# Optimization experiments

Hardware: AMD Instinct MI355X
Metric: run time of the kernel (lower is better)

Reference implementation:

```python
import math
import jax, jax.numpy as jnp
from jax import lax

D_MODEL = 1024
BATCH = 2
SEQ = 8192
DEPTH = 2

CHUNK = 64
Q_BLOCK = 128
ROPE_THETA = 500000.0
EPS = 1e-6

GLA_HEADS = 4
GLA_KEY_DIM = D_MODEL // 2
GLA_VAL_DIM = D_MODEL
GLA_DK = GLA_KEY_DIM // GLA_HEADS
GLA_DV = GLA_VAL_DIM // GLA_HEADS
GLA_LOW_RANK = 16
GLA_GATE_NORMALIZER = 16.0

SSM_D_INNER = 2 * D_MODEL
SSM_HEAD_DIM = 64
SSM_HEADS = SSM_D_INNER // SSM_HEAD_DIM
SSM_GROUPS = 4
SSM_HEADS_PER_GROUP = SSM_HEADS // SSM_GROUPS
SSM_STATE = 128
SSM_CONV_W = 4
SSM_BC_WIDTH = SSM_GROUPS * SSM_STATE
SSM_CONV_DIM = SSM_D_INNER + 2 * SSM_BC_WIDTH

DIFF_HEADS = 8
DIFF_HEAD_DIM = 64
DIFF_V_DIM = 2 * DIFF_HEAD_DIM
DIFF_QK_WIDTH = DIFF_HEADS * 2 * DIFF_HEAD_DIM
DIFF_V_WIDTH = DIFF_HEADS * DIFF_V_DIM
ROT_DIM = DIFF_HEAD_DIM // 4
DIFF_SUBLN_EPS = 1e-5

N_BRANCHES = 3
D_FF = 4 * D_MODEL

IN_SPLITS = (GLA_KEY_DIM, GLA_KEY_DIM, GLA_VAL_DIM, GLA_LOW_RANK, GLA_VAL_DIM,
             SSM_D_INNER, SSM_CONV_DIM, SSM_HEADS,
             DIFF_QK_WIDTH, DIFF_QK_WIDTH, DIFF_V_WIDTH,
             N_BRANCHES * D_MODEL)
IN_COLS = (GLA_KEY_DIM + GLA_KEY_DIM + GLA_VAL_DIM + GLA_LOW_RANK + GLA_VAL_DIM
           + SSM_D_INNER + SSM_CONV_DIM + SSM_HEADS
           + DIFF_QK_WIDTH + DIFF_QK_WIDTH + DIFF_V_WIDTH + N_BRANCHES * D_MODEL)


F32 = jnp.float32


def _rms(x, eps=EPS):
    xf = x.astype(F32)
    return xf * lax.rsqrt(jnp.mean(xf * xf, axis=-1, keepdims=True) + eps)


def rmsnorm(x, g):
    return (_rms(x) * g.astype(F32)).astype(x.dtype)


def _split_points():
    pts = []
    acc = 0
    for s in IN_SPLITS[:-1]:
        acc += s
        pts.append(acc)
    return pts


def segsum(t):
    T = t.shape[-1]
    tr = jnp.broadcast_to(t[..., :, None], t.shape + (T,))
    strict = jnp.tril(jnp.ones((T, T), bool), -1)
    cs = jnp.cumsum(jnp.where(strict, tr, 0.0), axis=-2)
    return jnp.where(jnp.tril(jnp.ones((T, T), bool)), cs, -jnp.inf)


def gla_mixer(q, k, v, gk_low, g_out, w_gk2, b_gk, norm_g):
    bsz, s_len, _ = q.shape
    nc = s_len // CHUNK
    gk = jax.nn.log_sigmoid(gk_low.astype(F32) @ w_gk2.astype(F32) + b_gk.astype(F32)) / GLA_GATE_NORMALIZER

    def to_chunks(t, d):
        return t.astype(F32).reshape(bsz, nc, CHUNK, GLA_HEADS, d).transpose(1, 0, 3, 2, 4)

    qc = to_chunks(q, GLA_DK) * (GLA_DK ** -0.5)
    kc = to_chunks(k, GLA_DK)
    vc = to_chunks(v, GLA_DV)
    bc = jnp.cumsum(to_chunks(gk, GLA_DK), axis=-2)
    causal = jnp.tril(jnp.ones((CHUNK, CHUNK), bool))

    def step(state, inp):
        qi, ki, vi, bi = inp
        o_inter = jnp.einsum('bhcd,bhde->bhce', qi * jnp.exp(bi), state)
        rel = bi[:, :, :, None, :] - bi[:, :, None, :, :]
        decay = jnp.exp(jnp.where(causal[:, :, None], rel, -jnp.inf))
        scores = jnp.einsum('bhid,bhjd,bhijd->bhij', qi, ki, decay)
        o = o_inter + jnp.einsum('bhij,bhje->bhie', scores, vi)
        b_last = bi[:, :, -1:, :]
        state = state * jnp.exp(b_last)[:, :, 0, :, None] + jnp.einsum(
            'bhcd,bhce->bhde', ki * jnp.exp(b_last - bi), vi)
        return state, o

    s0 = jnp.zeros((bsz, GLA_HEADS, GLA_DK, GLA_DV), F32)
    _, o = lax.scan(step, s0, (qc, kc, vc, bc))
    o = o.transpose(1, 0, 3, 2, 4).reshape(bsz, s_len, GLA_HEADS, GLA_DV)
    g = g_out.astype(F32).reshape(bsz, s_len, GLA_HEADS, GLA_DV)
    o = _rms(o) * norm_g.astype(F32) * jax.nn.silu(g)
    return o.reshape(bsz, s_len, GLA_VAL_DIM).astype(q.dtype)


def ssd_mixer(z, xbc, dt_raw, conv_w, conv_b, dt_bias, a_log, d_skip, norm_g):
    bsz, s_len, _ = z.shape
    nc = s_len // CHUNK
    G, R, P, N = SSM_GROUPS, SSM_HEADS_PER_GROUP, SSM_HEAD_DIM, SSM_STATE
    xp = jnp.pad(xbc.astype(F32), ((0, 0), (SSM_CONV_W - 1, 0), (0, 0)))
    conv = conv_b.astype(F32)
    for i in range(SSM_CONV_W):
        conv = conv + xp[:, i:i + s_len, :] * conv_w[i].astype(F32)
    xbc = jax.nn.silu(conv)
    xs = xbc[..., :SSM_D_INNER]
    bm = xbc[..., SSM_D_INNER:SSM_D_INNER + SSM_BC_WIDTH]
    cm = xbc[..., SSM_D_INNER + SSM_BC_WIDTH:]
    dt = jax.nn.softplus(dt_raw.astype(F32) + dt_bias.astype(F32))
    a = -jnp.exp(a_log.astype(F32))

    x_c = xs.reshape(bsz, nc, CHUNK, G, R, P)
    dtc = dt.reshape(bsz, nc, CHUNK, G, R)
    xdt = x_c * dtc[..., None]
    bc = bm.reshape(bsz, nc, CHUNK, G, N)
    cc = cm.reshape(bsz, nc, CHUNK, G, N)
    da = (dtc * a.reshape(G, R)).transpose(0, 3, 4, 1, 2)
    a_cum = jnp.cumsum(da, axis=-1)

    lmat = jnp.exp(segsum(da))
    y_diag = jnp.einsum('bclgn,bcsgn,bgrcls,bcsgrp->bclgrp', cc, bc, lmat, xdt)
    decay_states = jnp.exp(a_cum[..., -1:] - a_cum)
    states = jnp.einsum('bclgn,bgrcl,bclgrp->bcgrpn', bc, decay_states, xdt)
    states = jnp.concatenate([jnp.zeros_like(states[:, :1]), states], axis=1)
    chunk_decay = jnp.exp(segsum(jnp.pad(a_cum[..., -1], ((0, 0), (0, 0), (0, 0), (1, 0)))))
    states = jnp.einsum('bgrzc,bcgrpn->bzgrpn', chunk_decay, states)[:, :-1]
    y_off = jnp.einsum('bclgn,bcgrpn,bgrcl->bclgrp', cc, states, jnp.exp(a_cum))
    y = y_diag + y_off + x_c * d_skip.astype(F32).reshape(G, R)[:, :, None]
    y = y.reshape(bsz, s_len, SSM_D_INNER) * jax.nn.silu(z.astype(F32))
    y = _rms(y.reshape(bsz, s_len, G, SSM_D_INNER // G)).reshape(bsz, s_len, SSM_D_INNER)
    return (y * norm_g.astype(F32)).astype(z.dtype)


def partial_rope(t, cos, sin):
    half = ROT_DIM // 2
    t1 = t[..., :half]
    t2 = t[..., half:ROT_DIM]
    return jnp.concatenate([t1 * cos - t2 * sin, t2 * cos + t1 * sin, t[..., ROT_DIM:]], axis=-1)


def diff_mixer(q, k, v, positions, lq1, lk1, lq2, lk2, norm_g, lambda_init):
    bsz, s_len, _ = q.shape
    nb = s_len // Q_BLOCK
    q = q.astype(F32).reshape(bsz, s_len, DIFF_HEADS, 2, DIFF_HEAD_DIM)
    k = k.astype(F32).reshape(bsz, s_len, DIFF_HEADS, 2, DIFF_HEAD_DIM)
    v = v.astype(F32).reshape(bsz, s_len, DIFF_HEADS, DIFF_V_DIM)
    inv_freq = ROPE_THETA ** (-jnp.arange(0, ROT_DIM, 2, dtype=F32) / ROT_DIM)
    ang = positions.astype(F32)[..., None] * inv_freq
    cos = jnp.cos(ang)[:, :, None, None, :]
    sin = jnp.sin(ang)[:, :, None, None, :]
    q = partial_rope(q, cos, sin)
    k = partial_rope(k, cos, sin)
    lam = (jnp.exp(jnp.sum(lq1.astype(F32) * lk1.astype(F32)))
           - jnp.exp(jnp.sum(lq2.astype(F32) * lk2.astype(F32))) + lambda_init)

    qb = q.reshape(bsz, nb, Q_BLOCK, DIFF_HEADS, 2, DIFF_HEAD_DIM).transpose(1, 0, 3, 4, 2, 5)
    kt = k.transpose(0, 2, 3, 1, 4)
    vt = v.transpose(0, 2, 1, 3)
    key_chunk = jnp.arange(s_len) // CHUNK
    scale = DIFF_HEAD_DIM ** -0.5

    def attend(args):
        q_blk, blk = args
        q_chunk = (blk * Q_BLOCK + jnp.arange(Q_BLOCK)) // CHUNK
        allowed = key_chunk[None, :] <= q_chunk[:, None]
        s = jnp.einsum('bhtqd,bhtkd->bhtqk', q_blk, kt) * scale
        p = jax.nn.softmax(jnp.where(allowed, s, -jnp.inf), axis=-1)
        w = p[:, :, 0] - lam * p[:, :, 1]
        return jnp.einsum('bhqk,bhkd->bhqd', w, vt)

    o = lax.map(attend, (qb, jnp.arange(nb)))
    o = o.transpose(1, 0, 3, 2, 4).reshape(bsz, s_len, DIFF_HEADS, DIFF_V_DIM)
    o = _rms(o, DIFF_SUBLN_EPS) * norm_g.astype(F32) * (1.0 - lambda_init)
    return o.reshape(bsz, s_len, DIFF_V_WIDTH).astype(positions.dtype if False else jnp.result_type(norm_g))


def setup_inputs(seed: int = 0) -> dict:
    key = jax.random.key(seed)
    ks = jax.random.split(key, 32)

    def nrm(k, shape, scale):
        return jax.random.normal(k, shape, F32) * scale

    x = jax.random.normal(ks[0], (BATCH, SEQ, D_MODEL), F32)
    offset = jax.random.randint(ks[1], (BATCH,), 0, 4096, dtype=jnp.int32)
    positions = offset[:, None] + jnp.arange(SEQ, dtype=jnp.int32)[None, :]
    dt = jnp.exp(jax.random.uniform(ks[10], (DEPTH, SSM_HEADS), F32, math.log(1e-3), math.log(1e-1)))
    return {
        'x': x,
        'positions': positions,
        'norm_mix_g': 1.0 + nrm(ks[2], (DEPTH, D_MODEL), 0.01),
        'w_in': nrm(ks[3], (DEPTH, D_MODEL, IN_COLS), D_MODEL ** -0.5),
        'b_gate': nrm(ks[4], (DEPTH, N_BRANCHES * D_MODEL), 0.01),
        'gla_w_gk2': nrm(ks[5], (DEPTH, GLA_LOW_RANK, GLA_KEY_DIM), GLA_LOW_RANK ** -0.5),
        'gla_b_gk': nrm(ks[6], (DEPTH, GLA_KEY_DIM), 0.01),
        'gla_norm_g': 1.0 + nrm(ks[7], (DEPTH, GLA_DV), 0.01),
        'ssm_conv_w': nrm(ks[8], (DEPTH, SSM_CONV_W, SSM_CONV_DIM), SSM_CONV_W ** -0.5),
        'ssm_conv_b': nrm(ks[9], (DEPTH, SSM_CONV_DIM), 0.01),
        'ssm_dt_bias': dt + jnp.log(-jnp.expm1(-dt)),
        'ssm_a_log': jnp.log(jax.random.uniform(ks[11], (DEPTH, SSM_HEADS), F32, 1.0, 16.0)),
        'ssm_d': 1.0 + nrm(ks[12], (DEPTH, SSM_HEADS), 0.01),
        'ssm_norm_g': 1.0 + nrm(ks[13], (DEPTH, SSM_D_INNER), 0.01),
        'diff_lq1': nrm(ks[14], (DEPTH, DIFF_HEAD_DIM), 0.1),
        'diff_lk1': nrm(ks[15], (DEPTH, DIFF_HEAD_DIM), 0.1),
        'diff_lq2': nrm(ks[16], (DEPTH, DIFF_HEAD_DIM), 0.1),
        'diff_lk2': nrm(ks[17], (DEPTH, DIFF_HEAD_DIM), 0.1),
        'diff_norm_g': 1.0 + nrm(ks[18], (DEPTH, DIFF_V_DIM), 0.01),
        'w_br_gla': nrm(ks[19], (DEPTH, GLA_VAL_DIM, D_MODEL), GLA_VAL_DIM ** -0.5),
        'w_br_ssm': nrm(ks[20], (DEPTH, SSM_D_INNER, D_MODEL), SSM_D_INNER ** -0.5),
        'w_br_diff': nrm(ks[21], (DEPTH, DIFF_V_WIDTH, D_MODEL), DIFF_V_WIDTH ** -0.5),
        'w_out': nrm(ks[22], (DEPTH, D_MODEL, D_MODEL), D_MODEL ** -0.5),
        'norm_mlp_g': 1.0 + nrm(ks[23], (DEPTH, D_MODEL), 0.01),
        'w_mlp_up': nrm(ks[24], (DEPTH, D_MODEL, D_FF), D_MODEL ** -0.5),
        'w_mlp_down': nrm(ks[25], (DEPTH, D_FF, D_MODEL), D_FF ** -0.5),
        'norm_final_g': 1.0 + nrm(ks[26], (D_MODEL,), 0.01),
    }


# ... rest of the reference not shown
```

## Files before the change

### kernel.hip

```cpp
#include <hip/hip_runtime.h>
#include <hip/hip_cooperative_groups.h>
#include <cstdio>
#include <cstdint>
namespace cg = cooperative_groups;

#define LAS __attribute__((address_space(3)))
#define DI __device__ __forceinline__
typedef unsigned short bf16_t;
typedef short bf16x8 __attribute__((ext_vector_type(8)));
typedef short s16x4 __attribute__((ext_vector_type(4)));
typedef float f32x4 __attribute__((ext_vector_type(4)));
typedef float f32x16 __attribute__((ext_vector_type(16)));
typedef unsigned u32x4 __attribute__((ext_vector_type(4)));
typedef unsigned u32x2 __attribute__((ext_vector_type(2)));
typedef float f32x2_t __attribute__((ext_vector_type(2)));
typedef __bf16 bf16x2_t __attribute__((ext_vector_type(2)));

DI unsigned pk2(float lo, float hi) { f32x2_t v = {lo, hi}; bf16x2_t b = __builtin_convertvector(v, bf16x2_t); return __builtin_bit_cast(unsigned, b); }
DI bf16_t f2bf(float f) { return (bf16_t)(pk2(f, 0.f) & 0xffffu); }
DI float bf2f(unsigned b) { return __uint_as_float(b << 16); }
DI float bflo(unsigned w) { return __uint_as_float(w << 16); }
DI float bfhi(unsigned w) { return __uint_as_float(w & 0xffff0000u); }
DI f32x4 mfma16(bf16x8 a, bf16x8 b, f32x4 c) { return __builtin_amdgcn_mfma_f32_16x16x32_bf16(a, b, c, 0, 0, 0); }
DI f32x16 mfma32(bf16x8 a, bf16x8 b, f32x16 c) { return __builtin_amdgcn_mfma_f32_32x32x16_bf16(a, b, c, 0, 0, 0); }
// ... 649 lines not shown
    const bf16_t* BCc = (const bf16_t*)(ws + WS_STG);
    const float* small = (const float*)(ws + WS_SMALL);
    float* ssq = (float*)(ws + WS_SSQ);
    const float* states = (const float*)(ws + WS_STS) + (size_t)(sc * 32 + head) * 8192;
    const float* cw = p.in[8] + (size_t)l * 4 * 3072; const float* cbias = p.in[9] + l * 3072;
    const float dtb = p.in[10][l * 32 + head], aneg = -__expf(p.in[11][l * 32 + head]), Dh = p.in[12][l * 32 + head];
    f32x4 st[2][4];
#pragma unroll
    for (int nbl = 0; nbl < 2; ++nbl)
#pragma unroll
        for (int pb = 0; pb < 4; ++pb) { const int nbk = 2 * wl + nbl; st[nbl][pb] = *(const f32x4*)(states + ((size_t)(nbk * 4 + pb) * 64 + lane) * 4);
            *(LAS u32x2*)(gl + H2_SB + (16 * pb + r16) * 272 + (16 * nbk + quad * 4) * 2) = (u32x2){pk2(st[nbl][pb][0], st[nbl][pb][1]), pk2(st[nbl][pb][2], st[nbl][pb][3])}; }
    const int px = tl & 63, tq = tl >> 6;
    float wx[4];
#pragma unroll
    for (int i = 0; i < 4; ++i) wx[i] = cw[i * 3072 + head * 64 + px];
    const float bx = cbias[head * 64 + px];
    for (int j = 0; j < 4; ++j) {
        const int t0 = tok0 + 64 * j, s0 = t0 & (SEQ - 1);
        if (wl == 0) {
            const float dt = softplusf_(small[(size_t)(t0 + lane) * 64 + 16 + head] + dtb);
            float cs = dt * aneg;
#pragma unroll
            for (int o = 1; o < 64; o <<= 1) { const float v = __shfl_up(cs, o); if (lane >= o) cs += v; }
            ((LAS float*)(gl + H2_ACUM))[lane] = cs; ((LAS float*)(gl + H2_DTV))[lane] = dt;
            if (lane == 63) ((LAS float*)(gl + H2_MISC))[0] = cs;
        }
        __syncthreads();
        const float alast = ((const LAS float*)(gl + H2_MISC))[0];
        {
            float xv[19];
#pragma unroll
            for (int k = 0; k < 19; ++k) { const int tt = tq * 16 - 3 + k; xv[k] = (s0 + tt >= 0) ? bf2f(Xb[(size_t)(t0 + tt) * 1024 + px]) : 0.f; }
            unsigned a1[8], a2[8]; float e1[2], e2[2];
#pragma unroll
            for (int i = 0; i < 16; ++i) { const int t = tq * 16 + i;
                const float cv = bx + xv[i] * wx[0] + xv[i + 1] * wx[1] + xv[i + 2] * wx[2] + xv[i + 3] * wx[3];
                const float xd = siluf_(cv) * ((const LAS float*)(gl + H2_DTV))[t];
                e1[i & 1] = xd; e2[i & 1] = xd * __expf(alast - ((const LAS float*)(gl + H2_ACUM))[t]);
                if (i & 1) { a1[i >> 1] = pk2(e1[0], e1[1]); a2[i >> 1] = pk2(e2[0], e2[1]); } }
            *(LAS u32x4*)(gl + H2_XDT + px * 144 + tq * 32) = (u32x4){a1[0], a1[1], a1[2], a1[3]}; *(LAS u32x4*)(gl + H2_XDT + px * 144 + tq * 32 + 16) = (u32x4){a1[4], a1[5], a1[6], a1[7]};
            *(LAS u32x4*)(gl + H2_XD2 + px * 144 + tq * 32) = (u32x4){a2[0], a2[1], a2[2], a2[3]}; *(LAS u32x4*)(gl + H2_XD2 + px * 144 + tq * 32 + 16) = (u32x4){a2[4], a2[5], a2[6], a2[7]};
        }
#pragma unroll
        for (int i = 0; i < 2; ++i) { const int pid = tid + 512 * i, c8 = pid >> 6, t = pid & 63;
            const u32x4 v = *(const u32x4*)(BCc + (size_t)(t0 + t) * 1024 + g * 128 + c8 * 8);
            *(LAS u32x4*)(lds + H2_BN + t * 272 + c8 * 16) = v;
            LAS bf16_t* bt = (LAS bf16_t*)(lds + H2_BT) + (c8 * 8) * 72 + t;
#pragma unroll
            for (int e = 0; e < 4; ++e) { bt[(2 * e) * 72] = (bf16_t)(v[e] & 0xffffu); bt[(2 * e + 1) * 72] = (bf16_t)(v[e] >> 16); }
            const u32x4 cv = *(const u32x4*)(BCc + (size_t)(t0 + t) * 1024 + 512 + g * 128 + c8 * 8); *(LAS u32x4*)(lds + H2_CN + t * 272 + c8 * 16) = cv; }
        __syncthreads();
        f32x4 y[4];
        const int tb = wl, t = 16 * tb + r16;
        const float act = ((const LAS float*)(gl + H2_ACUM))[t], dtt = ((const LAS float*)(gl + H2_DTV))[t];
#pragma unroll
        for (int e = 0; e < 4; ++e) { const int sb = e;
            f32x4 a = (f32x4){0.f, 0.f, 0.f, 0.f};
            if (sb <= tb) a = mm16<4>(a, lds + H2_BN + sb * 16 * 272, 272, lds + H2_CN + tb * 16 * 272, 272, lane);
            const int sb0 = 16 * sb + quad * 4;
            float v[4];
#pragma unroll
            for (int jj = 0; jj < 4; ++jj) { const int s = sb0 + jj; float val = 0.f;
                if (s <= t) val = a[jj] * __expf(act - ((const LAS float*)(gl + H2_ACUM))[s]);
                if (s == t) val += Dh * __builtin_amdgcn_rcpf(dtt);
                v[jj] = val; }
            *(LAS u32x2*)(gl + H2_GL + t * 144 + sb0 * 2) = (u32x2){pk2(v[0], v[1]), pk2(v[2], v[3])};
            y[e] = mm16<4>((f32x4){0.f, 0.f, 0.f, 0.f}, gl + H2_SB + e * 16 * 272, 272, lds + H2_CN + tb * 16 * 272, 272, lane);
            y[e] = y[e] * __expf(act);
        }
        __syncthreads();
        u32x2 zin[4];
#pragma unroll
        for (int e = 0; e < 4; ++e) zin[e] = *(const u32x2*)(Zb + (size_t)(t0 + t) * 1024 + 16 * e + quad * 4);
        asm volatile("" ::: "memory");
#pragma unroll
        for (int e = 0; e < 4; ++e) { const int pb = e;
            y[e] = mm16<2>(y[e], gl + H2_XDT + pb * 16 * 144, 144, gl + H2_GL + tb * 16 * 144, 144, lane);
            bf16_t* zp = Zb + (size_t)(t0 + t) * 1024 + 16 * pb + quad * 4;
            const u32x2 zw = zin[e];
            f32x4 r; r[0] = y[e][0] * siluf_(bflo(zw.x)); r[1] = y[e][1] * siluf_(bfhi(zw.x)); r[2] = y[e][2] * siluf_(bflo(zw.y)); r[3] = y[e][3] * siluf_(bfhi(zw.y));
            float ss = r[0] * r[0] + r[1] * r[1] + r[2] * r[2] + r[3] * r[3];
            ss += __shfl_xor(ss, 16); ss += __shfl_xor(ss, 32);
            if (quad == 0) atomicAdd(ssq + (size_t)(t0 + t) * 4 + g, ss);
            *(u32x2*)zp = (u32x2){pk2(r[0], r[1]), pk2(r[2], r[3])}; }
        {
            const float da = __expf(alast);
#pragma unroll
            for (int nbl = 0; nbl < 2; ++nbl)
#pragma unroll
                for (int pb = 0; pb < 4; ++pb) { const int nbk = 2 * wl + nbl; st[nbl][pb] = st[nbl][pb] * da;
                    st[nbl][pb] = mm16<2>(st[nbl][pb], lds + H2_BT + nbk * 16 * 144, 144, gl + H2_XD2 + pb * 16 * 144, 144, lane);
                    *(LAS u32x2*)(gl + H2_SB + (16 * pb + r16) * 272 + (16 * nbk + quad * 4) * 2) = (u32x2){pk2(st[nbl][pb][0], st[nbl][pb][1]), pk2(st[nbl][pb][2], st[nbl][pb][3])}; }
        }
        __syncthreads();
    }
}

constexpr int L_ACUM = 0, L_DTV = 1024, L_TOT = 2048, L_XD2 = 2304, L_BT = 36096;
DI void ssd_local(const Params& p, int l, int un, LAS unsigned char* lds) {
    const int tid = opaque_tid(), lane = tid & 63, w = __builtin_amdgcn_readfirstlane(tid >> 6);
    const int sc = un >> 5, head = un & 31, g = head >> 3, tok0 = sc * 256, s0 = tok0 & (SEQ - 1);
    unsigned char* ws = p.ws;
    const bf16_t* Xb = (const bf16_t*)(ws + WS_R + (size_t)(2 + (head >> 4)) * BLK) + (head & 15) * 64;
    const bf16_t* BCc = (const bf16_t*)(ws + WS_STG);
    const float* small = (const float*)(ws + WS_SMALL);
    float* states = (float*)(ws + WS_STS) + (size_t)un * 8192;
    const float* cw = p.in[8] + (size_t)l * 4 * 3072; const float* cbias = p.in[9] + l * 3072;
    const float dtb = p.in[10][l * 32 + head], aneg = -__expf(p.in[11][l * 32 + head]);
    if (w < 4) {
        const int t = w * 64 + lane; const float dt = softplusf_(small[(size_t)(tok0 + t) * 64 + 16 + head] + dtb);
        float cs = dt * aneg;
#pragma unroll
        for (int o = 1; o < 64; o <<= 1) { const float v = __shfl_up(cs, o); if (lane >= o) cs += v; }
        ((LAS float*)(lds + L_ACUM))[t] = cs; ((LAS float*)(lds + L_DTV))[t] = dt;
        if (lane == 63) ((LAS float*)(lds + L_TOT))[w] = cs;
    }
    __syncthreads();
    const float t0_ = ((const LAS float*)(lds + L_TOT))[0], t1_ = ((const LAS float*)(lds + L_TOT))[1], t2_ = ((const LAS float*)(lds + L_TOT))[2], t3_ = ((const LAS float*)(lds + L_TOT))[3];
    const float atot = t0_ + t1_ + t2_ + t3_;
    {
        const int px = tid & 63, tq = tid >> 6;
        float wx[4];
#pragma unroll
        for (int i = 0; i < 4; ++i) wx[i] = cw[i * 3072 + head * 64 + px];
        const float bx = cbias[head * 64 + px];
        const float offq = (tq >= 6) ? t0_ + t1_ + t2_ : (tq >= 4) ? t0_ + t1_ : (tq >= 2) ? t0_ : 0.f;
#pragma unroll
        for (int c4 = 0; c4 < 4; ++c4) { const int tb = tq * 32 + c4 * 8;
            float xv[11];
#pragma unroll
            for (int k = 0; k < 11; ++k) { const int tt = tb - 3 + k; xv[k] = (s0 + tt >= 0) ? bf2f(Xb[(size_t)(tok0 + tt) * 1024 + px]) : 0.f; }
            unsigned a2[4]; float e2[2];
#pragma unroll
            for (int i = 0; i < 8; ++i) { const int t = tb + i;
                const float cv = bx + xv[i] * wx[0] + xv[i + 1] * wx[1] + xv[i + 2] * wx[2] + xv[i + 3] * wx[3];
                e2[i & 1] = siluf_(cv) * ((const LAS float*)(lds + L_DTV))[t] * __expf(atot - offq - ((const LAS float*)(lds + L_ACUM))[t]);
                if (i & 1) a2[i >> 1] = pk2(e2[0], e2[1]); }
            *(LAS u32x4*)(lds + L_XD2 + px * 528 + tb * 2) = (u32x4){a2[0], a2[1], a2[2], a2[3]}; }
    }
#pragma unroll
    for (int i = 0; i < 8; ++i) { const int pid = tid + 512 * i, c8 = pid >> 8, t = pid & 255;
        const u32x4 v = *(const u32x4*)(BCc + (size_t)(tok0 + t) * 1024 + g * 128 + c8 * 8);
        LAS bf16_t* bt = (LAS bf16_t*)(lds + L_BT) + (c8 * 8) * 264 + t;
#pragma unroll
        for (int e = 0; e < 4; ++e) { bt[(2 * e) * 264] = (bf16_t)(v[e] & 0xffffu); bt[(2 * e + 1) * 264] = (bf16_t)(v[e] >> 16); } }
    __syncthreads();
#pragma unroll
    for (int pb = 0; pb < 4; ++pb) { const f32x4 st = mm16<8>((f32x4){0.f, 0.f, 0.f, 0.f}, lds + L_BT + w * 16 * 528, 528, lds + L_XD2 + pb * 16 * 528, 528, lane);
        *(f32x4*)(states + ((size_t)(w * 4 + pb) * 64 + lane) * 4) = st; }
    if (tid == 0) ((float*)(ws + WS_DECS))[un] = __expf(atot);
    __syncthreads();
}
DI void ssd_scan(const Params& p) {
    const int gid = blockIdx.x * 512 + opaque_tid();
    for (int it = gid; it < 131072; it += gridDim.x * 512) {
        const int chain = it >> 11, e = it & 2047, b = chain >> 5, head = chain & 31;
        f32x4* st = (f32x4*)(p.ws + WS_STS); const float* dec = (const float*)(p.ws + WS_DECS);
        f32x4 run = (f32x4){0.f, 0.f, 0.f, 0.f};
        for (int hb = 0; hb < 4; ++hb) {
            f32x4 u[8];
#pragma unroll
            for (int s = 0; s < 8; ++s) u[s] = st[(size_t)((b * 32 + hb * 8 + s) * 32 + head) * 2048 + e];
            asm volatile("" ::: "memory");
#pragma unroll
            for (int s = 0; s < 8; ++s) { const int un = (b * 32 + hb * 8 + s) * 32 + head; const float dc = dec[un];
                st[(size_t)un * 2048 + e] = run; run = run * dc + u[s]; }
        }
    }
}

typedef short v4i16_t __attribute__((ext_vector_type(4)));
DI s16x4 vtr(const LAS unsigned char* p) { return __builtin_bit_cast(s16x4, __builtin_amdgcn_ds_read_tr16_b64_v4i16((LAS v4i16_t*)p)); }
constexpr int A_K = 0, A_V = 34816, A_X = 0, A_Y = 65536, A_NG = 100352;
DI void attn_unit(const Params& p, int b, int h, int qb, float lam, float oscale, LAS unsigned char* lds) {
    const int tid = opaque_tid(), lane = tid & 63, w = __builtin_amdgcn_readfirstlane(tid >> 6), rg = w & 3, sub = w >> 2, q = lane & 31, hh = lane >> 5;
    bf16_t* Qd = (bf16_t*)(p.ws + WS_R + 4 * BLK); const bf16_t* Kd = (const bf16_t*)(p.ws + WS_R + 5 * BLK); const bf16_t* Vd = (const bf16_t*)(p.ws + WS_R + 6 * BLK);
    const int tok0 = b * SEQ + qb * 128;
    bf16x8 qf[4];
    { const bf16_t* qp = Qd + (size_t)(tok0 + rg * 32 + q) * 1024 + h * 128 + sub * 64 + hh * 8;
#pragma unroll
      for (int ks = 0; ks < 4; ++ks) qf[ks] = *(const bf16x8*)(qp + ks * 16); }
    const int NT = 2 * qb + 2;
    u32x4 kr[2], vr[2];
    const int prow = tid >> 4, pc16 = tid & 15;
#define ATT_LOAD(t) do { _Pragma("unroll") for (int i_ = 0; i_ < 2; ++i_) { const size_t off_ = (size_t)(b * SEQ + (t) * 64 + prow + 32 * i_) * 1024 + h * 128 + pc16 * 8; \
        kr[i_] = *(const u32x4*)(Kd + off_); vr[i_] = *(const u32x4*)(Vd + off_); } } while (0)
#define ATT_STORE(buf) do { _Pragma("unroll") for (int i_ = 0; i_ < 2; ++i_) { const int o_ = (buf) * 17408 + (prow + 32 * i_) * 272 + pc16 * 16; \
        *(LAS u32x4*)(lds + A_K + o_) = kr[i_]; *(LAS u32x4*)(lds + A_V + (buf) * 18432 + (prow + 32 * i_) * 288 + pc16 * 16) = vr[i_]; } } while (0)
    f32x16 o[4];
#pragma unroll
    for (int db = 0; db < 4; ++db)
#pragma unroll
        for (int i = 0; i < 16; ++i) o[db][i] = 0.f;
    float m_run = -1e30f, l_run = 0.f;
    const float C2 = 0.18033688011112042f;
    ATT_LOAD(0); ATT_STORE(0); ATT_LOAD(1);
    __syncthreads();
    const int i16 = lane & 15, blk = (lane >> 4) & 1;
    for (int t = 0; t < NT; ++t) {
        if (t + 1 < NT) ATT_STORE((t + 1) & 1);
        if (t + 2 < NT) ATT_LOAD(t + 2);
        if (t <= 2 * qb + (rg >> 1)) {
            const LAS unsigned char* Kb = lds + A_K + (t & 1) * 17408; const LAS unsigned char* Vb = lds + A_V + (t & 1) * 18432;
            f32x16 s0, s1;
#pragma unroll
            for (int i = 0; i < 16; ++i) { s0[i] = 0.f; s1[i] = 0.f; }
#pragma unroll
            for (int ks = 0; ks < 4; ++ks) { const LAS unsigned char* kp = Kb + q * 272 + (sub * 64 + ks * 16 + hh * 8) * 2;
                s0 = mfma32(*(const LAS bf16x8*)kp, qf[ks], s0); s1 = mfma32(*(const LAS bf16x8*)(kp + 32 * 272), qf[ks], s1); }
            float mx = fmaxf(s0[0], s1[0]);
#pragma unroll
            for (int i = 1; i < 16; ++i) mx = fmaxf(mx, fmaxf(s0[i], s1[i]));
            mx = fmaxf(mx, __shfl_xor(mx, 32));
            const float m_new = fmaxf(m_run, mx), negm = -m_new * C2;
            if (__any(m_new > m_run)) {
                const float alpha = __builtin_amdgcn_exp2f((m_run - m_new) * C2);
                l_run *= alpha;
#pragma unroll
                for (int db = 0; db < 4; ++db)
#pragma unroll
                    for (int i = 0; i < 16; ++i) o[db][i] *= alpha;
            }
            float sum = 0.f;
#pragma unroll
            for (int i = 0; i < 16; ++i) { s0[i] = __builtin_amdgcn_exp2f(fmaf(s0[i], C2, negm)); s1[i] = __builtin_amdgcn_exp2f(fmaf(s1[i], C2, negm)); sum += s0[i] + s1[i]; }
            l_run += sum; m_run = m_new;
            bf16x8 pf[2][2];
#pragma unroll
            for (int s = 0; s < 2; ++s) {
                pf[0][s] = __builtin_bit_cast(bf16x8, (u32x4){pk2(s0[8 * s], s0[8 * s + 1]), pk2(s0[8 * s + 2], s0[8 * s + 3]), pk2(s0[8 * s + 4], s0[8 * s + 5]), pk2(s0[8 * s + 6], s0[8 * s + 7])});
                pf[1][s] = __builtin_bit_cast(bf16x8, (u32x4){pk2(s1[8 * s], s1[8 * s + 1]), pk2(s1[8 * s + 2], s1[8 * s + 3]), pk2(s1[8 * s + 4], s1[8 * s + 5]), pk2(s1[8 * s + 6], s1[8 * s + 7])}); }
#pragma unroll
            for (int kb = 0; kb < 2; ++kb)
#pragma unroll
                for (int s = 0; s < 2; ++s) { const LAS unsigned char* vp = Vb + (32 * kb + 16 * s + 4 * hh + (i16 >> 2)) * 288 + blk * 32 + (i16 & 3) * 8;
#pragma unroll
                    for (int db = 0; db < 4; ++db) { const s16x4 lo = vtr(vp + db * 64), hi = vtr(vp + db * 64 + 8 * 288);
                        const bf16x8 vf = (bf16x8){lo[0], lo[1], lo[2], lo[3], hi[0], hi[1], hi[2], hi[3]};
                        o[db] = mfma32(vf, pf[kb][s], o[db]); } }
        }
        __syncthreads();
    }
#undef ATT_LOAD
#undef ATT_STORE
    const float l_tot = l_run + __shfl_xor(l_run, 32);
    LAS float* X = (LAS float*)(lds + A_X) + rg * 4096;
    if (sub == 1) { const float inv = lam / l_tot;
#pragma unroll
        for (int db = 0; db < 4; ++db)
#pragma unroll
            for (int i = 0; i < 16; ++i) X[(db * 16 + i) * 64 + lane] = o[db][i] * inv; }
    __syncthreads();
    if (sub == 0) { const float inv = 1.f / l_tot; float ss = 0.f;
#pragma unroll
        for (int db = 0; db < 4; ++db)
#pragma unroll
            for (int i = 0; i < 16; ++i) { const float v = o[db][i] * inv - X[(db * 16 + i) * 64 + lane]; o[db][i] = v; ss += v * v; }
        ss += __shfl_xor(ss, 32);
        const float rs = rsqrtf(ss * (1.f / 128.f) + 1e-5f) * oscale;
        LAS bf16_t* Y = (LAS bf16_t*)(lds + A_Y) + rg * (32 * 136);
        const LAS float* ngl = (const LAS float*)(lds + A_NG);
#pragma unroll
        for (int db = 0; db < 4; ++db)
#pragma unroll
            for (int i = 0; i < 16; ++i) { const int dv = 32 * db + crow(i, hh); Y[q * 136 + dv] = f2bf(o[db][i] * rs * ngl[dv]); }
        asm volatile("s_waitcnt lgkmcnt(0)" ::: "memory");
#pragma unroll
        for (int k = 0; k < 8; ++k) { const int piece = lane + 64 * k, row = piece >> 4, c16 = piece & 15;
            const u32x4 v = *(const LAS u32x4*)((const LAS unsigned char*)Y + row * 272 + c16 * 16);
            *(u32x4*)(Qd + (size_t)(tok0 + rg * 32 + row) * 1024 + h * 128 + c16 * 8) = v; }
    }
    __syncthreads();
}
DI void attn_phase(const Params& p, int l, LAS unsigned char* lds, int vcu) {
    const int tid = opaque_tid();
    float d1 = 0.f, d2 = 0.f;
    for (int i = 0; i < 64; ++i) { d1 += p.in[14][l * 64 + i] * p.in[15][l * 64 + i]; d2 += p.in[16][l * 64 + i] * p.in[17][l * 64 + i]; }
    const float lambda_init = (l == 0) ? 0.2f : 0.35550906759096934f;
    const float lam = expf(d1) - expf(d2) + lambda_init;
    if (tid < 128) ((LAS float*)(lds + A_NG))[tid] = p.in[18][l * 128 + tid];
    __syncthreads();
    for (int i = 0; i < 4; ++i)
        for (int vc = vcu; vc < 256; vc += gridDim.x) {
            const int bh = vc >> 4, s = vc & 15; const int qb = (i == 0) ? s : (i == 1) ? 31 - s : (i == 2) ? 32 + s : 63 - s;
            attn_unit(p, bh >> 3, bh & 7, qb, lam, 1.f - lambda_init, lds);
        }
}

DI void final_norm(const Params& p) {
    const float* rowsq = (const float*)(p.ws + WS_ROWSQ) + 4 * T; const float* g = p.in[26];
    const int gt = blockIdx.x * 512 + opaque_tid(), NTH = gridDim.x * 512;
    for (int i0 = gt; i0 < T * 256; i0 += 4 * NTH) {
        f32x4 v[4];
#pragma unroll
        for (int k = 0; k < 4; ++k) { const int i = i0 + k * NTH; if (i < T * 256) v[k] = *(const f32x4*)(p.out + (size_t)(i >> 8) * 1024 + (i & 255) * 4); }
        asm volatile("" ::: "memory");
#pragma unroll
        for (int k = 0; k < 4; ++k) { const int i = i0 + k * NTH; if (i < T * 256) { const int row = i >> 8, c = (i & 255) * 4;
            const float rs = rsqrtf(rowsq[row] * (1.f / 1024.f) + EPS); const f32x4 gv = *(const f32x4*)(g + c);
            *(f32x4*)(p.out + (size_t)row * 1024 + c) = v[k] * rs * gv; } }
    }
}


DI void gemv2(float* out, int ldo, const float* in, int ldi, const float* W, int ldw, int K, int N, int kchunk) {
    const int tid = opaque_tid(), lane = tid & 63, wave = __builtin_amdgcn_readfirstlane(tid >> 6);
    const int gw = blockIdx.x * 8 + wave, NGW = gridDim.x * 8, nstrip = (N + 63) / 64, nk = K / 128;
    for (int job = gw; job < nstrip * nk; job += NGW) {
        const int strip = job % nstrip, kq = job / nstrip, col = strip * 64 + lane; const bool ok = col < N;
        const float* wp = W + (size_t)(kq * 128) * ldw + (ok ? col : 0);
        const float* i0 = in + kq * 128; const float* i1 = in + ldi + kq * 128;
        float a0 = 0.f, a1 = 0.f;
        for (int kk = 0; kk < 2; ++kk) {
            const float h0 = i0[kk * 64 + lane], h1 = i1[kk * 64 + lane];
#pragma unroll
            for (int k = 0; k < 64; ++k) { const float wv = wp[(size_t)(kk * 64 + k) * ldw];
                a0 += __uint_as_float(__builtin_amdgcn_readlane(__float_as_uint(h0), k)) * wv; a1 += __uint_as_float(__builtin_amdgcn_readlane(__float_as_uint(h1), k)) * wv; }
        }
        if (ok) { atomicAdd(out + col, a0); atomicAdd(out + ldo + col, a1); }
    }
}
DI void side_init(const Params& p) {
    const int tid = opaque_tid(), lane = tid & 63, wave = __builtin_amdgcn_readfirstlane(tid >> 6);
    const int gt = blockIdx.x * 512 + tid, NTH = gridDim.x * 512, gw = blockIdx.x * 8 + wave, NGW = gridDim.x * 8;
    float* z = (float*)(p.ws + SB_PROJ);
    for (int i = gt; i < (int)((SB_END - SB_PROJ) / 4); i += NTH) z[i] = 0.f;
    float* hn = (float*)(p.ws + SB_HN);
    for (int r = gw; r < 128; r += NGW) { const int row = (r >> 6) * SEQ + (r & 63);
        const f32x4* xr = (const f32x4*)(p.in[0] + (size_t)row * 1024) + lane; f32x4 v[4]; float s2 = 0.f;
#pragma unroll
        for (int j = 0; j < 4; ++j) { v[j] = xr[64 * j]; s2 += v[j][0] * v[j][0] + v[j][1] * v[j][1] + v[j][2] * v[j][2] + v[j][3] * v[j][3]; }
        const float rs = rsqrtf(wave_sum(s2) * (1.f / 1024.f) + EPS);
#pragma unroll
        for (int j = 0; j < 4; ++j) { const f32x4 g = *((const f32x4*)p.in[2] + lane + 64 * j); *((f32x4*)(hn + (size_t)r * 1024) + lane + 64 * j) = v[j] * rs * g; } }
}
DI void side_kv(const Params& p) {
    const int tid = opaque_tid(), lane = tid & 63, wave = __builtin_amdgcn_readfirstlane(tid >> 6);
    const int gw = blockIdx.x * 8 + wave, NGW = gridDim.x * 8;
    const float* hn = (const float*)(p.ws + SB_HN); float* kv = (float*)(p.ws + SB_KV);
    for (int job = gw; job < 4096; job += NGW) {
        const int strip = job & 31, grp = (job >> 5) & 15, kq = job >> 9, col = strip * 64 + lane;
        const float* wp = p.in[3] + (size_t)(kq * 128) * INC + 9264 + col; const float* hp = hn + (size_t)(grp * 8) * 1024 + kq * 128;
        float a[8];
#pragma unroll
        for (int t = 0; t < 8; ++t) a[t] = 0.f;
        for (int kk = 0; kk < 2; ++kk) {
            float h[8];
#pragma unroll
            for (int t = 0; t < 8; ++t) h[t] = hp[t * 1024 + kk * 64 + lane];
#pragma unroll 16
            for (int k = 0; k < 64; ++k) { const float wv = wp[(size_t)(kk * 64 + k) * INC];
#pragma unroll
                for (int t = 0; t < 8; ++t) a[t] += __uint_as_float(__builtin_amdgcn_readlane(__float_as_uint(h[t]), k)) * wv; }
        }
#pragma unroll
        for (int t = 0; t < 8; ++t) atomicAdd(kv + (size_t)(grp * 8 + t) * 2048 + col, a[t]);
    }
}
DI void rope_cs(int pos, int i, float& cs, float& sn) {
    const double cf[8] = {0.15915494309189535, 0.03086376340470123, 0.005985185712713705, 0.001160663641240061, 0.00022507907903927653, 4.364795279280289e-05, 8.464330808241401e-06, 1.6414262627950345e-06};
    double c = cf[0];
#pragma unroll
    for (int q = 1; q < 8; ++q) c = (i == q) ? cf[q] : c;
    double rv = (double)pos * c; rv -= floor(rv); const float fr = (float)rv; sn = __builtin_amdgcn_sinf(fr); cs = __builtin_amdgcn_cosf(fr);
}
DI float wave_max(float v) {
#pragma unroll
    for (int o = 1; o < 64; o <<= 1) v = fmaxf(v, __shfl_xor(v, o));
    return v;
}
DI void side_mixers(const Params& p, int b, LAS unsigned char* lds) {
    const int tid = opaque_tid(), lane = tid & 63, w = __builtin_amdgcn_readfirstlane(tid >> 6);
    const float* P = (const float*)(p.ws + SB_PROJ) + b * 14384; float* Y = (float*)(p.ws + SB_Y) + b * 4096; float* KV = (float*)(p.ws + SB_KV) + (size_t)b * 64 * 2048;
    LAS float* cx = (LAS float*)lds; LAS float* ypre = cx + 3072; LAS float* lg = ypre + 2048; LAS float* pr = lg + 1024; LAS float* red = pr + 1024; LAS float* qr = red + 64;
    const int* pos = (const int*)p.in[1] + b * SEQ;
    __syncthreads();
    if (w < 4) { float qk = P[w * 128 + lane] * P[512 + w * 128 + lane] + P[w * 128 + 64 + lane] * P[512 + w * 128 + 64 + lane]; float vv = 0.f;
#pragma unroll
        for (int k = 0; k < 4; ++k) { const float v = P[1024 + w * 256 + k * 64 + lane]; vv += v * v; }
        qk = wave_sum(qk); vv = wave_sum(vv);
        if (lane == 0) { red[w] = qk * 0.08838834764831845f; red[4 + w] = vv * (1.f / 256.f); } }
    for (int c = tid; c < 3072; c += 512) cx[c] = siluf_(p.in[9][c] + p.in[8][3 * 3072 + c] * P[5136 + c]);
    if (tid < 32) red[8 + tid] = softplusf_(P[8208 + tid] + p.in[10][tid]);
    __syncthreads();
    for (int i = tid; i < 1024; i += 512) { const int h = i >> 8; const float p00 = red[h], o = p00 * P[1024 + i];
        Y[i] = o * rsqrtf(p00 * p00 * red[4 + h] + EPS) * p.in[7][i & 255] * siluf_(P[2064 + i]); }
    if (w < 4) { float cb = cx[2560 + w * 128 + lane] * cx[2048 + w * 128 + lane] + cx[2560 + w * 128 + 64 + lane] * cx[2048 + w * 128 + 64 + lane]; cb = wave_sum(cb); if (lane == 0) red[40 + w] = cb; }
    __syncthreads();
    for (int i = tid; i < 2048; i += 512) { const int head = i >> 6; ypre[i] = (red[40 + (head >> 3)] * red[8 + head] + p.in[12][head]) * cx[i] * siluf_(P[3088 + i]); }
    __syncthreads();
    if (w < 4) { float ss = 0.f;
#pragma unroll
        for (int k = 0; k < 8; ++k) { const float v = ypre[w * 512 + k * 64 + lane]; ss += v * v; }
// ... 54 lines not shown
        const float rs = rsqrtf(tot * (1.f / 1024.f) + EPS);
        for (int c = tid; c < 1024; c += 512) dst[c] = src[c] * rs * g[c];
        if (step == 100) { const size_t row = (size_t)b * SEQ; bf16_t* xb = (bf16_t*)(ws + WS_XB);
            for (int c = tid; c < 1024; c += 512) { p.out[row * 1024 + c] = src[c]; xb[row * 1024 + c] = f2bf(src[c]); }
            if (tid == 0) ((float*)(ws + WS_ROWSQ))[2 * T + row] = tot; }
        __syncthreads();
    } else if (step == 8) {
        const float* up = (const float*)(ws + SB_UP) + b * 4096; float* hh = (float*)(ws + SB_HH) + b * 4096;
        for (int c = tid; c < 4096; c += 512) { const float r = fmaxf(up[c], 0.f); hh[c] = r * r; }
        for (int c = tid; c < 1024; c += 512) ((float*)(ws + SB_X1))[b * 1024 + c] = ((const float*)(ws + SB_XM))[b * 1024 + c];
    }
}
DI void side_phase(const Params& p, int l, int k, LAS unsigned char* lds) {
    unsigned char* ws = p.ws; const int bid = blockIdx.x;
    if (l == 0) {
        if (k == 0) side_init(p);
        else if (k == 1) { gemv2((float*)(ws + SB_PROJ), 14384, (const float*)(ws + SB_HN), 64 * 1024, p.in[3], INC, 1024, INC, 128); side_kv(p); }
        else if (k == 2) { if (bid < 2) side_mixers(p, bid, lds); }
        else if (k == 3) { float* br = (float*)(ws + SB_BR); const float* y = (const float*)(ws + SB_Y);
            gemv2(br, 3072, y, 4096, p.in[19], 1024, 1024, 1024, 128); gemv2(br + 1024, 3072, y + 1024, 4096, p.in[20], 1024, 2048, 1024, 128); gemv2(br + 2048, 3072, y + 3072, 4096, p.in[21], 1024, 1024, 1024, 128); }
        else if (k == 4) { if (bid < 2) side_glue(p, 4, bid, lds); }
        else if (k == 5) gemv2((float*)(ws + SB_XM), 1024, (const float*)(ws + SB_MIX), 1024, p.in[22], 1024, 1024, 1024, 128);
        else if (k == 6) { if (bid < 2) side_glue(p, 6, bid, lds); }
        else if (k == 7) gemv2((float*)(ws + SB_UP), 4096, (const float*)(ws + SB_H2), 1024, p.in[24], 4096, 1024, 4096, 128);
        else if (k == 8) { if (bid < 2) side_glue(p, 8, bid, lds); }
        else if (k == 9) gemv2((float*)(ws + SB_X1), 1024, (const float*)(ws + SB_HH), 4096, p.in[25], 1024, 4096, 1024, 128);
    } else {
        if (k == 0) { if (bid < 2) side_glue(p, 100, bid, lds); }
        else if (k == 1) gemv2((float*)(ws + SB_QK1), 1024, (const float*)(ws + SB_HN1), 1024, p.in[3] + (size_t)1024 * INC, INC, 1024, 1024, 128);
    }
}


DI void grid_bar(unsigned* ctr, unsigned target) {
    asm volatile("s_waitcnt vmcnt(0)" ::: "memory");
    __syncthreads();
    if (threadIdx.x == 0) {
        __builtin_amdgcn_fence(__ATOMIC_RELEASE, "agent");
        asm volatile("s_waitcnt vmcnt(0)" ::: "memory");
        __hip_atomic_fetch_add(ctr, 1u, __ATOMIC_RELAXED, __HIP_MEMORY_SCOPE_AGENT);
        while (__hip_atomic_load(ctr, __ATOMIC_RELAXED, __HIP_MEMORY_SCOPE_AGENT) < target) __builtin_amdgcn_s_sleep(8);
        __builtin_amdgcn_fence(__ATOMIC_ACQUIRE, "agent");
        asm volatile("s_waitcnt vmcnt(0)" ::: "memory");
    }
    __syncthreads();
}


#define XB_TMO      128
#define XB_XCNT(j)  (256  + 64 * (j))
#define XB_XSUB(j)  (1280 + 64 * (j))
#define XB_XGEN(j)  (2304 + 64 * (j))
#define XB_TOP      3328
#define XB_TOPGEN   3392
#define XCD_BAR_WORDS 3456
#define XB_SPIN_CAP (1u << 22)
DI unsigned xb_ld(unsigned* p)              { return __hip_atomic_load(p, __ATOMIC_RELAXED, __HIP_MEMORY_SCOPE_AGENT); }
DI unsigned xb_add(unsigned* p, unsigned v) { return __hip_atomic_fetch_add(p, v, __ATOMIC_RELAXED, __HIP_MEMORY_SCOPE_AGENT); }
DI unsigned xb_xcc_id() { return (unsigned)__builtin_amdgcn_s_getreg((3 << 11) | 20) & 0xFu; }
#define XB_SPIN(cond, bar) do { unsigned _sp = 0; while (cond) { __builtin_amdgcn_s_sleep(1); \
    if ((++_sp & 255u) == 0u) { if (xb_ld(&(bar)[XB_TMO])) break; if (_sp > XB_SPIN_CAP) { atomicAdd(&(bar)[XB_TMO], 1u); break; } } } } while (0)
DI void xcd_barrier_complete(unsigned* bar, unsigned x, unsigned& nloc, unsigned& nx) {
    const unsigned G = gridDim.x;
    unsigned sum, cnt, mine, sp = 0u;
    for (;;) {
        sum = 0u; cnt = 0u; mine = 0u;
#pragma unroll
        for (unsigned j = 0; j < 16; ++j) { const unsigned c = xb_ld(&bar[XB_XCNT(j)]); sum += c; cnt += (c > 0u) ? 1u : 0u; mine = (j == x) ? c : mine; }
        if (sum == G) break;
        __builtin_amdgcn_s_sleep(1);
        if ((++sp & 255u) == 0u) { if (xb_ld(&bar[XB_TMO])) break; if (sp > XB_SPIN_CAP) { atomicAdd(&bar[XB_TMO], 1u); break; } }
    }
    nloc = mine > 0u ? mine : 1u; nx = cnt > 0u ? cnt : 1u;
}
DI void xcd_barrier(unsigned* bar, volatile LAS unsigned* st) {
    asm volatile("s_waitcnt vmcnt(0)" ::: "memory");
    __syncthreads();
    if (threadIdx.x == 0) {
        const unsigned x = xb_xcc_id();
        __builtin_amdgcn_s_waitcnt(0);
        unsigned nloc = st[0], nx = st[1];
        if (nloc == 0u) { xcd_barrier_complete(bar, x, nloc, nx); st[0] = nloc; st[1] = nx; }
        const unsigned old = xb_add(&bar[XB_XSUB(x)], 1u);
        const unsigned gen = old / nloc;
        if (old + 1u == (gen + 1u) * nloc) {
            __builtin_amdgcn_fence(__ATOMIC_RELEASE, "agent");
            asm volatile("s_waitcnt vmcnt(0)" ::: "memory");
            const unsigned og = xb_add(&bar[XB_TOP], 1u);
            const unsigned tg = og / nx;
            if (og + 1u == (tg + 1u) * nx) xb_add(&bar[XB_TOPGEN], 1u);
            else XB_SPIN(xb_ld(&bar[XB_TOPGEN]) == tg, bar);
            __builtin_amdgcn_fence(__ATOMIC_ACQUIRE, "agent");
            xb_add(&bar[XB_XGEN(x)], 1u);
            asm volatile("s_waitcnt vmcnt(0)" ::: "memory");
        } else {
            XB_SPIN(xb_ld(&bar[XB_XGEN(x)]) == gen, bar);
            __builtin_amdgcn_fence(__ATOMIC_ACQUIRE, "agent");
            asm volatile("s_waitcnt vmcnt(0)" ::: "memory");
        }
    }
    __syncthreads();
}

constexpr int NPHASE = 31, PPL = 15;
#ifndef PH_MASK
#define PH_MASK 0xFFFFFFFFu
#endif
#define EN(k_) ((PH_MASK >> (k_)) & 1u)
constexpr int LDS_BYTES = 147456;
template <bool COOP> __global__ void __launch_bounds__(512, 2) mk(Params p) {
    extern __shared__ __attribute__((aligned(16))) unsigned char lds_raw[];
    LAS unsigned char* lds = (LAS unsigned char*)lds_raw;
    unsigned char* ws = p.ws;
    float* rowsq = (float*)(ws + WS_ROWSQ);
    bf16_t* xb = (bf16_t*)(ws + WS_XB); bf16_t* mixb = (bf16_t*)(ws + WS_MIXB); bf16_t* R = (bf16_t*)(ws + WS_R);
    const unsigned char* wt = ws + WS_WT;
    const int G = gridDim.x, bid = blockIdx.x;
    volatile LAS unsigned* xst = (volatile LAS unsigned*)(lds + LDS_BYTES - 16);
    if (threadIdx.x == 0) { xst[0] = 0u; xst[1] = 0u; (void)xb_add((unsigned*)(ws + WS_BAR) + XB_XCNT(xb_xcc_id()), 1u); }
    __syncthreads();
    const int vcu = (G % 8 == 0) ? (bid % 8) * (G / 8) + bid / 8 : bid;
    for (int ph = p.ph_lo; ph < p.ph_hi; ++ph) {
        if (ph == 30) { final_norm(p); }
        else {
            const int l = ph / PPL, k = ph % PPL;
            if (EN(0) && k == 0) phase_prep(p, l, lds);
            else if (k == 1 || k == 6) {
                const bool gd = (k == 1);
                pg8::Gemm g{xb, (const bf16_t*)(wt + (gd ? WT_GD : WT_S)), T, gd ? 8448 : 6144, 1024, 1024, 1024};
                pg8::StaticOrder S; S.init(T, g.N, G, bid);
                EpiIn E{R, rowsq + (2 * l) * T, (float*)(ws + WS_SMALL), gd ? 32 : -1, gd ? 3 : 5, gd ? 7 : -1,
                        p.in[4] + l * 3072 + (gd ? 0 : 1024), p.in[4] + l * 3072 + 2048};
                pg8::gemm_phase(lds, g, S, E);
            }
            else if (EN(2) && k == 2) { rope_pass(p); for (int un = vcu; un < 256; un += G) gla_unit<1>(p, l, un, lds); }
            else if (EN(3) && k == 3) { gla_scan(p); attn_phase(p, l, lds, vcu); }
            else if (EN(4) && k == 4) { for (int un = vcu; un < 256; un += G) gla_unit<3>(p, l, un, lds); }
            else if (k == 5 || k == 11) {
                const int nrun = (k == 5) ? 2 : 4;
                for (int r = 0; r < nrun; ++r) {
                    pg8::Gemm g; EpiMix E;
                    if (k == 5) {
                        g = pg8::Gemm{R + (size_t)(r == 0 ? 2 : 4) * (BLK / 2), (const bf16_t*)(wt + (r == 0 ? WT_GLA : WT_DIFF)), T, 1024, 1024, 1024, 1024};
                        E = EpiMix{mixb, R + (size_t)(r == 0 ? 3 : 7) * (BLK / 2), nullptr, 0, r == 0 ? 1 : 0};
                    } else {
                        g = pg8::Gemm{R + (size_t)(r >> 1) * (BLK / 2) + (r & 1) * 512, (const bf16_t*)(wt + WT_SSM) + r * 512, T, 1024, 512, 1024, 2048};
                        E = EpiMix{mixb, R + (size_t)5 * (BLK / 2), (const float*)(ws + WS_SSQ), r, 0};
                    }
                    pg8::StaticOrder S; S.init(T, 1024, G, bid);
                    pg8::gemm_phase(lds, g, S, E);
                }
            }
            else if (k == 7) { conv_bc(p, l); }
            else if (k == 8) { for (int un = vcu; un < 2048; un += G) ssd_local(p, l, un, lds); }
            else if (k == 9) { ssd_scan(p); }
            else if (k == 10) { for (int un = vcu; un < 1024; un += G) ssd_unit2(p, l, un, lds); }
            else if (k == 12 || k == 14) {
                const bool dn = (k == 14);
                pg8::Gemm g{dn ? R : mixb, (const bf16_t*)(wt + (dn ? WT_DOWN : WT_OUT)), T, 1024, dn ? 4096 : 1024, dn ? 4096 : 1024, dn ? 4096 : 1024};
                pg8::StaticOrder S; S.init(T, 1024, G, bid);
                EpiRes E{(l == 0 && !dn) ? p.in[0] : p.out, p.out, xb, rowsq + (2 * l + (dn ? 2 : 1)) * T};
                pg8::gemm_phase(lds, g, S, E);
            }
            else if (k == 13) {
                pg8::Gemm g{xb, (const bf16_t*)(wt + WT_UP), T, 4096, 1024, 1024, 1024};
                pg8::StaticOrder S; S.init(T, 4096, G, bid);
                EpiUp E{R, rowsq + (2 * l + 1) * T};
                pg8::gemm_phase(lds, g, S, E);
            }
        }
        if (ph < 30) side_phase(p, ph / PPL, ph % PPL, lds);
        if (COOP) { if (ph + 1 < p.ph_hi) { if (p.ph_hi < 0) cg::this_grid().sync();
            xcd_barrier((unsigned*)(ws + WS_BAR), xst); } }
    }
}

extern "C" void kernel_launch(void* const* d_in, const int* in_sizes, int n_in, void* d_out, int out_size, void* d_ws, size_t ws_size, hipStream_t stream) {
    static int grid = 0;
    if (grid == 0) {
        if (n_in != 27 || out_size != T * 1024 || ws_size < WS_END) { fprintf(stderr, "kernel_launch: unexpected shapes/ws (n_in %d out %d ws %zu need %zu)\n", n_in, out_size, ws_size, (size_t)WS_END); grid = -1; return; }
        int dev = 0, cus = 0, per_cu = 0;
        (void)hipGetDevice(&dev); (void)hipDeviceGetAttribute(&cus, hipDeviceAttributeMultiprocessorCount, dev);
        (void)hipFuncSetAttribute((const void*)mk<true>, hipFuncAttributeMaxDynamicSharedMemorySize, LDS_BYTES);
        (void)hipOccupancyMaxActiveBlocksPerMultiprocessor(&per_cu, (const void*)mk<true>, 512, LDS_BYTES);
        if (per_cu < 1) fprintf(stderr, "kernel_launch: occupancy query says %d blocks/CU\n", per_cu);
        (void)hipGetLastError();
        grid = cus;
    }
    if (grid < 0) return;
    Params p{};
    for (int i = 0; i < 27; ++i) p.in[i] = (const float*)d_in[i];
    p.out = (float*)d_out; p.ws = (unsigned char*)d_ws;
    p.ph_lo = 0; p.ph_hi = NPHASE;
    (void)hipMemsetAsync((unsigned char*)d_ws + WS_BAR, 0, 16384, stream);
    void* args[] = {&p};
    hipError_t e = hipLaunchCooperativeKernel((const void*)mk<true>, dim3(grid), dim3(512), args, LDS_BYTES, stream);
    if (e != hipSuccess) fprintf(stderr, "cooperative launch failed: %s (grid %d)\n", hipGetErrorString(e), grid);
}
```

Baseline: 5.067 ms.

## Process two SSD heads per block and stage 128-key tiles in attention

Adds ssd_local2, which handles two heads of the same group per 512-thread block. Each 256-thread half computes its own cumsum and conv input, while the shared B tile is loaded into LDS once, halving the unit count from 2048 to 1024. The differential-attention loop now loads and stores K/V in 128-row pairs, processing two 64-key subtiles per barrier, which halves the number of __syncthreads and pipeline steps. The cost is doubled LDS buffers for attention (up to 143KB), which may reduce occupancy, and a coarser causal granularity.

```diff
diff --git a/kernel.hip b/kernel.hip
--- a/kernel.hip
+++ b/kernel.hip
@@ -825,6 +825,66 @@
     if (tid == 0) ((float*)(ws + WS_DECS))[un] = __expf(atot);
     __syncthreads();
 }
+
+constexpr int M2_GRP = 36096, M2_ACUM = 0, M2_DTV = 1024, M2_TOT = 2048, M2_XD2 = 2304, M2_BT = 72192;
+DI void ssd_local2(const Params& p, int l, int un, LAS unsigned char* lds) {
+    const int tid = opaque_tid(), lane = tid & 63, w = __builtin_amdgcn_readfirstlane(tid >> 6);
+    const int gI = w >> 2, wl = w & 3, tl = tid & 255;
+    const int sc = un >> 4, head = 2 * (un & 15) + gI, g = head >> 3, tok0 = sc * 256, s0 = tok0 & (SEQ - 1);
+    unsigned char* ws = p.ws;
+    LAS unsigned char* gl = lds + gI * M2_GRP;
+    const bf16_t* Xb = (const bf16_t*)(ws + WS_R + (size_t)(2 + (head >> 4)) * BLK) + (head & 15) * 64;
+    const bf16_t* BCc = (const bf16_t*)(ws + WS_STG);
+    const float* small = (const float*)(ws + WS_SMALL);
+    float* states = (float*)(ws + WS_STS) + (size_t)(sc * 32 + head) * 8192;
+    const float* cw = p.in[8] + (size_t)l * 4 * 3072; const float* cbias = p.in[9] + l * 3072;
+    const float dtb = p.in[10][l * 32 + head], aneg = -__expf(p.in[11][l * 32 + head]);
+    {
+        const int t = wl * 64 + lane; const float dt = softplusf_(small[(size_t)(tok0 + t) * 64 + 16 + head] + dtb);
+        float cs = dt * aneg;
+#pragma unroll
+        for (int o = 1; o < 64; o <<= 1) { const float v = __shfl_up(cs, o); if (lane >= o) cs += v; }
+        ((LAS float*)(gl + M2_ACUM))[t] = cs; ((LAS float*)(gl + M2_DTV))[t] = dt;
+        if (lane == 63) ((LAS float*)(gl + M2_TOT))[wl] = cs;
+    }
+    __syncthreads();
+    const float t0_ = ((const LAS float*)(gl + M2_TOT))[0], t1_ = ((const LAS float*)(gl + M2_TOT))[1], t2_ = ((const LAS float*)(gl + M2_TOT))[2], t3_ = ((const LAS float*)(gl + M2_TOT))[3];
+    const float atot = t0_ + t1_ + t2_ + t3_;
+    {
+        const int px = tl & 63, tq = tl >> 6;
+        float wx[4];
+#pragma unroll
+        for (int i = 0; i < 4; ++i) wx[i] = cw[i * 3072 + head * 64 + px];
+        const float bx = cbias[head * 64 + px];
+        const float offq = (tq == 3) ? t0_ + t1_ + t2_ : (tq == 2) ? t0_ + t1_ : (tq == 1) ? t0_ : 0.f;
+        for (int c8 = 0; c8 < 8; ++c8) { const int tb = tq * 64 + c8 * 8;
+            float xv[11];
+#pragma unroll
+            for (int k = 0; k < 11; ++k) { const int tt = tb - 3 + k; xv[k] = (s0 + tt >= 0) ? bf2f(Xb[(size_t)(tok0 + tt) * 1024 + px]) : 0.f; }
+            unsigned a2[4]; float e2[2];
+#pragma unroll
+            for (int i = 0; i < 8; ++i) { const int t = tb + i;
+                const float cv = bx + xv[i] * wx[0] + xv[i + 1] * wx[1] + xv[i + 2] * wx[2] + xv[i + 3] * wx[3];
+                e2[i & 1] = siluf_(cv) * ((const LAS float*)(gl + M2_DTV))[t] * __expf(atot - offq - ((const LAS float*)(gl + M2_ACUM))[t]);
+                if (i & 1) a2[i >> 1] = pk2(e2[0], e2[1]); }
+            *(LAS u32x4*)(gl + M2_XD2 + px * 528 + tb * 2) = (u32x4){a2[0], a2[1], a2[2], a2[3]}; }
+    }
+#pragma unroll
+    for (int i = 0; i < 8; ++i) { const int pid = tid + 512 * i, c8 = pid >> 8, t = pid & 255;
+        const u32x4 v = *(const u32x4*)(BCc + (size_t)(tok0 + t) * 1024 + g * 128 + c8 * 8);
+        LAS bf16_t* bt = (LAS bf16_t*)(lds + M2_BT) + (c8 * 8) * 264 + t;
+#pragma unroll
+        for (int e = 0; e < 4; ++e) { bt[(2 * e) * 264] = (bf16_t)(v[e] & 0xffffu); bt[(2 * e + 1) * 264] = (bf16_t)(v[e] >> 16); } }
+    __syncthreads();
+#pragma unroll
+    for (int nbl = 0; nbl < 2; ++nbl)
+#pragma unroll
+        for (int pb = 0; pb < 4; ++pb) { const int nbk = 2 * wl + nbl;
+            const f32x4 st = mm16<8>((f32x4){0.f, 0.f, 0.f, 0.f}, lds + M2_BT + nbk * 16 * 528, 528, gl + M2_XD2 + pb * 16 * 528, 528, lane);
+            *(f32x4*)(states + ((size_t)(nbk * 4 + pb) * 64 + lane) * 4) = st; }
+    if (tl == 0) ((float*)(ws + WS_DECS))[sc * 32 + head] = __expf(atot);
+    __syncthreads();
+}
 DI void ssd_scan(const Params& p) {
     const int gid = blockIdx.x * 512 + opaque_tid();
     for (int it = gid; it < 131072; it += gridDim.x * 512) {
@@ -845,7 +905,7 @@
 
 typedef short v4i16_t __attribute__((ext_vector_type(4)));
 DI s16x4 vtr(const LAS unsigned char* p) { return __builtin_bit_cast(s16x4, __builtin_amdgcn_ds_read_tr16_b64_v4i16((LAS v4i16_t*)p)); }
-constexpr int A_K = 0, A_V = 34816, A_X = 0, A_Y = 65536, A_NG = 100352;
+constexpr int A_K = 0, A_V = 69632, A_X = 0, A_Y = 65536, A_NG = 143360;
 DI void attn_unit(const Params& p, int b, int h, int qb, float lam, float oscale, LAS unsigned char* lds) {
     const int tid = opaque_tid(), lane = tid & 63, w = __builtin_amdgcn_readfirstlane(tid >> 6), rg = w & 3, sub = w >> 2, q = lane & 31, hh = lane >> 5;
     bf16_t* Qd = (bf16_t*)(p.ws + WS_R + 4 * BLK); const bf16_t* Kd = (const bf16_t*)(p.ws + WS_R + 5 * BLK); const bf16_t* Vd = (const bf16_t*)(p.ws + WS_R + 6 * BLK);
@@ -854,13 +914,13 @@
     { const bf16_t* qp = Qd + (size_t)(tok0 + rg * 32 + q) * 1024 + h * 128 + sub * 64 + hh * 8;
 #pragma unroll
       for (int ks = 0; ks < 4; ++ks) qf[ks] = *(const bf16x8*)(qp + ks * 16); }
-    const int NT = 2 * qb + 2;
-    u32x4 kr[2], vr[2];
+    const int NP = qb + 1;
+    u32x4 kr[4], vr[4];
     const int prow = tid >> 4, pc16 = tid & 15;
-#define ATT_LOAD(t) do { _Pragma("unroll") for (int i_ = 0; i_ < 2; ++i_) { const size_t off_ = (size_t)(b * SEQ + (t) * 64 + prow + 32 * i_) * 1024 + h * 128 + pc16 * 8; \
+#define ATT_LOAD(pr) do { _Pragma("unroll") for (int i_ = 0; i_ < 4; ++i_) { const size_t off_ = (size_t)(b * SEQ + (pr) * 128 + prow + 32 * i_) * 1024 + h * 128 + pc16 * 8; \
         kr[i_] = *(const u32x4*)(Kd + off_); vr[i_] = *(const u32x4*)(Vd + off_); } } while (0)
-#define ATT_STORE(buf) do { _Pragma("unroll") for (int i_ = 0; i_ < 2; ++i_) { const int o_ = (buf) * 17408 + (prow + 32 * i_) * 272 + pc16 * 16; \
-        *(LAS u32x4*)(lds + A_K + o_) = kr[i_]; *(LAS u32x4*)(lds + A_V + (buf) * 18432 + (prow + 32 * i_) * 288 + pc16 * 16) = vr[i_]; } } while (0)
+#define ATT_STORE(buf) do { _Pragma("unroll") for (int i_ = 0; i_ < 4; ++i_) { \
+        *(LAS u32x4*)(lds + A_K + (buf) * 34816 + (prow + 32 * i_) * 272 + pc16 * 16) = kr[i_]; *(LAS u32x4*)(lds + A_V + (buf) * 36864 + (prow + 32 * i_) * 288 + pc16 * 16) = vr[i_]; } } while (0)
     f32x16 o[4];
 #pragma unroll
     for (int db = 0; db < 4; ++db)
@@ -868,14 +928,16 @@
         for (int i = 0; i < 16; ++i) o[db][i] = 0.f;
     float m_run = -1e30f, l_run = 0.f;
     const float C2 = 0.18033688011112042f;
-    ATT_LOAD(0); ATT_STORE(0); ATT_LOAD(1);
+    ATT_LOAD(0); ATT_STORE(0); if (NP > 1) ATT_LOAD(1);
     __syncthreads();
     const int i16 = lane & 15, blk = (lane >> 4) & 1;
-    for (int t = 0; t < NT; ++t) {
-        if (t + 1 < NT) ATT_STORE((t + 1) & 1);
-        if (t + 2 < NT) ATT_LOAD(t + 2);
+    for (int pr = 0; pr < NP; ++pr) {
+        if (pr + 1 < NP) ATT_STORE((pr + 1) & 1);
+        if (pr + 2 < NP) ATT_LOAD(pr + 2);
+      for (int hf = 0; hf < 2; ++hf) {
+        const int t = 2 * pr + hf;
         if (t <= 2 * qb + (rg >> 1)) {
-            const LAS unsigned char* Kb = lds + A_K + (t & 1) * 17408; const LAS unsigned char* Vb = lds + A_V + (t & 1) * 18432;
+            const LAS unsigned char* Kb = lds + A_K + (pr & 1) * 34816 + hf * 64 * 272; const LAS unsigned char* Vb = lds + A_V + (pr & 1) * 36864 + hf * 64 * 288;
             f32x16 s0, s1;
 #pragma unroll
             for (int i = 0; i < 16; ++i) { s0[i] = 0.f; s1[i] = 0.f; }
@@ -913,6 +975,7 @@
                         const bf16x8 vf = (bf16x8){lo[0], lo[1], lo[2], lo[3], hi[0], hi[1], hi[2], hi[3]};
                         o[db] = mfma32(vf, pf[kb][s], o[db]); } }
         }
+      }
         __syncthreads();
     }
 #undef ATT_LOAD
@@ -1273,7 +1336,7 @@
                 }
             }
             else if (k == 7) { conv_bc(p, l); }
-            else if (k == 8) { for (int un = vcu; un < 2048; un += G) ssd_local(p, l, un, lds); }
+            else if (k == 8) { for (int un = vcu; un < 1024; un += G) ssd_local2(p, l, un, lds); }
             else if (k == 9) { ssd_scan(p); }
             else if (k == 10) { for (int un = vcu; un < 1024; un += G) ssd_unit2(p, l, un, lds); }
             else if (k == 12 || k == 14) {
```

Measured after the change: 4.938 ms, median of 2. -2.5%, faster.
